# Performance work log

Measured on AMD Instinct MI355X. Metric: run time of the kernel, lower is better.

## Reference

```python
import jax, jax.numpy as jnp
from jax import lax

D_MODEL = 1024
BATCH = 1
SEQ = 16384
DEPTH = 1
DEC_BATCH = 16
DEC_SEQ = 32
PAST_LEN = 1024

CHUNK = 64
Q_BLOCK = 128

A_HEADS = 8
A_HEAD_DIM = 64
D_A = A_HEADS * A_HEAD_DIM
DECAY_LORA = 64
AAA_LORA = 64
GATE_LORA = 128
A_COLS = 3 * D_A + DECAY_LORA + AAA_LORA + GATE_LORA
A_SPLITS = (D_A, 2 * D_A, 3 * D_A, 3 * D_A + DECAY_LORA, 3 * D_A + DECAY_LORA + AAA_LORA)
LNX_EPS = A_HEAD_DIM * 1e-5

B_HEADS = 8
Q_LORA = 256
KV_LORA = 128
NOPE_DIM = 64
ROPE_DIM = 32
V_DIM = 64
D_B = B_HEADS * V_DIM
B_COLS = Q_LORA + KV_LORA + ROPE_DIM
ROPE_BASE = 10000.0
ATTN_SCALE = (NOPE_DIM + ROPE_DIM) ** -0.5
RMS_EPS = 1e-6

GATE_COLS = 2 * D_MODEL
N_IN = A_COLS + B_COLS + GATE_COLS

D_FF = -(-8 * D_MODEL // (3 * 256)) * 256
LN_EPS = 1e-5
DN_ALPHA = (2 * DEPTH) ** 0.25
DN_BETA = (8 * DEPTH) ** -0.25


def layer_norm(x, g, b):
    xf = x.astype(jnp.float32)
    mu = jnp.mean(xf, -1, keepdims=True)
    var = jnp.mean(jnp.square(xf - mu), -1, keepdims=True)
    return ((xf - mu) * lax.rsqrt(var + LN_EPS)).astype(x.dtype) * g + b


def rms_norm(x, g):
    xf = x.astype(jnp.float32)
    return (xf * lax.rsqrt(jnp.mean(xf * xf, -1, keepdims=True) + RMS_EPS)).astype(x.dtype) * g


def apply_rope(x, pos):
    half = ROPE_DIM // 2
    inv = ROPE_BASE ** (-jnp.arange(half, dtype=jnp.float32) / half)
    ang = pos.astype(jnp.float32)[:, None] * inv
    shape = (ang.shape[0],) + (1,) * (x.ndim - 3) + (half,)
    cos, sin = jnp.cos(ang).reshape(shape), jnp.sin(ang).reshape(shape)
    x1 = x[..., :half].astype(jnp.float32)
    x2 = x[..., half:].astype(jnp.float32)
    return jnp.concatenate([x1 * cos - x2 * sin, x1 * sin + x2 * cos], -1).astype(x.dtype)


def in_projection(x, w_in):
    p = x @ w_in
    return p[..., :A_COLS], p[..., A_COLS:A_COLS + B_COLS], p[..., A_COLS + B_COLS:]


def wkv_scan(r, w, k, v, aa, bb, s0):
    def step(S, inp):
        r_t, w_t, k_t, v_t, a_t, b_t = inp
        sa = jnp.einsum('bhvk,bhk->bhv', S, a_t)
        S = S * w_t[:, :, None, :] + sa[..., None] * b_t[:, :, None, :] + v_t[..., None] * k_t[:, :, None, :]
        return S, jnp.einsum('bhvk,bhk->bhv', S, r_t)
    xs = tuple(jnp.moveaxis(t, 1, 0) for t in (r, w, k, v, aa, bb))
    s_last, y = lax.scan(step, s0, xs)
    return s_last, jnp.moveaxis(y, 0, 1)


def rwkv_branch(p_a, shift_prev, wkv_prev, mu_shift, w0, w_w2, a0, w_a2, w_g2, k_k, k_a, r_k, lnx_g, lnx_b):
    B, T, _ = p_a.shape
    f32 = jnp.float32
    prev = jnp.concatenate([shift_prev.astype(p_a.dtype), p_a[:, :-1]], axis=1)
    xs = p_a + (prev - p_a) * mu_shift
    r, k, v, wd, ad, gd = jnp.split(xs, A_SPLITS, axis=-1)
    logw = -jax.nn.softplus(-(w0 + jnp.tanh(wd) @ w_w2).astype(f32)) - 0.5
    decay = jnp.exp(-jnp.exp(logw))
    a = jax.nn.sigmoid((a0 + ad @ w_a2).astype(f32))
    g = jax.nn.sigmoid(gd) @ w_g2
    heads = lambda t: t.astype(f32).reshape(B, T, A_HEADS, A_HEAD_DIM)
    kk = heads(k * k_k)
    kk = kk / jnp.maximum(jnp.linalg.norm(kk, axis=-1, keepdims=True), 1e-12)
    a_h = heads(a)
    k_h = heads(k.astype(f32) * (1.0 + (a - 1.0) * k_a.astype(f32)))
    r_h, v_h = heads(r), heads(v)
    s_last, y = wkv_scan(r_h, heads(decay), k_h, v_h, -kk, kk * a_h, wkv_prev.astype(f32))
    mu = jnp.mean(y, -1, keepdims=True)
    var = jnp.mean(jnp.square(y - mu), -1, keepdims=True)
    yn = ((y - mu) * lax.rsqrt(var + LNX_EPS)).reshape(B, T, D_A).astype(p_a.dtype) * lnx_g + lnx_b
    bonus = (jnp.sum(r_h * k_h * r_k.astype(f32), -1, keepdims=True) * v_h).reshape(B, T, D_A)
    out = (yn + bonus.astype(p_a.dtype)) * g
    return out, p_a[:, -1:], s_last.astype(wkv_prev.dtype)


def mla_project(p_b, pos, q_norm_g, w_uq, kv_norm_g):
    B, T, _ = p_b.shape
    cq = rms_norm(p_b[..., :Q_LORA], q_norm_g)
    ckv = rms_norm(p_b[..., Q_LORA:Q_LORA + KV_LORA], kv_norm_g)
    kpe = apply_rope(p_b[..., Q_LORA + KV_LORA:], pos)
    q = (cq @ w_uq).reshape(B, T, B_HEADS, NOPE_DIM + ROPE_DIM)
    return q[..., :NOPE_DIM], apply_rope(q[..., NOPE_DIM:], pos), ckv, kpe


def mla_expand(ckv, w_ukv):
    B, S, _ = ckv.shape
    kv = (ckv @ w_ukv).reshape(B, S, B_HEADS, NOPE_DIM + V_DIM)
    return kv[..., :NOPE_DIM], kv[..., NOPE_DIM:]


def attend(q_nope, q_pe, k_nope, k_pe, v, allowed):
    s = jnp.einsum('bqhd,bkhd->bhqk', q_nope, k_nope) + jnp.einsum('bqhr,bkr->bhqk', q_pe, k_pe)
    s = s.astype(jnp.float32) * ATTN_SCALE
    if allowed is not None:
        s = jnp.where(allowed, s, -jnp.inf)
    p = jax.nn.softmax(s, axis=-1).astype(v.dtype)
    return jnp.einsum('bhqk,bkhd->bqhd', p, v)


def mla_prompt_attention(q_nope, q_pe, k_nope, k_pe, v):
    B, S = q_nope.shape[:2]
    nb = S // Q_BLOCK
    blocks = lambda t: jnp.moveaxis(t.reshape((B, nb, Q_BLOCK) + t.shape[2:]), 1, 0)
    key_chunk = jnp.arange(S) // CHUNK

    def one_block(args):
        i, qn, qp = args
        q_chunk = (i * Q_BLOCK + jnp.arange(Q_BLOCK)) // CHUNK
        allowed = key_chunk[None, :] <= q_chunk[:, None]
        return attend(qn, qp, k_nope, k_pe, v, allowed)

    out = lax.map(one_block, (jnp.arange(nb), blocks(q_nope), blocks(q_pe)))
    return jnp.moveaxis(out, 0, 1).reshape(B, S, D_B)


def merge_and_channel_mix(x, y_a, y_b, g_cols, b_gate, w_o, ln1_g, ln1_b, w_gu, w_down, ln2_g, ln2_b):
    gates = jax.nn.sigmoid(g_cols + b_gate)
    m = gates[..., :D_MODEL] * y_a + gates[..., D_MODEL:] * y_b
    h = layer_norm(DN_ALPHA * x + m @ w_o, ln1_g, ln1_b)
    gu = h @ w_gu
    f = (jax.nn.silu(gu[..., :D_FF]) * gu[..., D_FF:]) @ w_down
    return layer_norm(DN_ALPHA * h + f, ln2_g, ln2_b)


def setup_inputs(seed: int = 0) -> dict:
    key = jax.random.key(seed)
    ks = iter(jax.random.split(key, 48))
    nrm = lambda shape, scale: jax.random.normal(next(ks), shape, jnp.float32) * scale
    return {
        "x_prompt": nrm((BATCH, SEQ, D_MODEL), 1.0),
        "x_sample": nrm((DEC_BATCH, DEC_SEQ, D_MODEL), 1.0),
        "cache_ckv": nrm((DEC_BATCH, PAST_LEN, KV_LORA), 1.0),
        "cache_kpe": nrm((DEC_BATCH, PAST_LEN, ROPE_DIM), 1.0),
        "state_wkv": nrm((DEC_BATCH, A_HEADS, A_HEAD_DIM, A_HEAD_DIM), 0.5),
        "state_shift": nrm((DEC_BATCH, 1, A_COLS), 1.0),
        "w_in": nrm((D_MODEL, N_IN), D_MODEL ** -0.5),
        "mu_shift": jax.random.uniform(next(ks), (A_COLS,), jnp.float32),
        "w0": nrm((D_A,), 0.5) - 0.5,
        "w_w2": nrm((DECAY_LORA, D_A), 0.1 * DECAY_LORA ** -0.5),
        "a0": nrm((D_A,), 0.5),
        "w_a2": nrm((AAA_LORA, D_A), 0.1 * AAA_LORA ** -0.5),
        "w_g2": nrm((GATE_LORA, D_A), GATE_LORA ** -0.5),
        "k_k": 0.85 + nrm((D_A,), 0.05),
        "k_a": 1.0 + nrm((D_A,), 0.05),
        "r_k": nrm((A_HEADS, A_HEAD_DIM), 0.1),
        "lnx_g": 1.0 + nrm((D_A,), 0.05),
        "lnx_b": nrm((D_A,), 0.02),
        "w_pa": nrm((D_A, D_MODEL), D_A ** -0.5),
        "q_norm_g": 1.0 + nrm((Q_LORA,), 0.05),
        "w_uq": nrm((Q_LORA, B_HEADS * (NOPE_DIM + ROPE_DIM)), Q_LORA ** -0.5),
        "kv_norm_g": 1.0 + nrm((KV_LORA,), 0.05),
        "w_ukv": nrm((KV_LORA, B_HEADS * (NOPE_DIM + V_DIM)), KV_LORA ** -0.5),
        "w_pb": nrm((D_B, D_MODEL), D_B ** -0.5),
        "b_gate": nrm((GATE_COLS,), 0.01),
        "w_o": nrm((D_MODEL, D_MODEL), DN_BETA * D_MODEL ** -0.5),
        "ln1_g": 1.0 + nrm((D_MODEL,), 0.05),
        "ln1_b": nrm((D_MODEL,), 0.02),
        "w_gu": nrm((D_MODEL, 2 * D_FF), D_MODEL ** -0.5),
        "w_down": nrm((D_FF, D_MODEL), DN_BETA * D_FF ** -0.5),
        "ln2_g": 1.0 + nrm((D_MODEL,), 0.05),
        "ln2_b": nrm((D_MODEL,), 0.02),
    }


def reference(x_prompt, x_sample, cache_ckv, cache_kpe, state_wkv, state_shift,
              w_in, mu_shift, w0, w_w2, a0, w_a2, w_g2, k_k, k_a, r_k, lnx_g, lnx_b, w_pa,
              q_norm_g, w_uq, kv_norm_g, w_ukv, w_pb,
              b_gate, w_o, ln1_g, ln1_b, w_gu, w_down, ln2_g, ln2_b):
    rwkv_w = (mu_shift, w0, w_w2, a0, w_a2, w_g2, k_k, k_a, r_k, lnx_g, lnx_b)
    tail_w = (b_gate, w_o, ln1_g, ln1_b, w_gu, w_down, ln2_g, ln2_b)

    y_prompt = x_prompt
    ckv_p = kpe_p = wkv_p = shift_p = None
    for _ in range(DEPTH):
        Bp, Tp, _ = y_prompt.shape
        pa, pb, pg = in_projection(y_prompt, w_in)
        shift0 = jnp.zeros((Bp, 1, A_COLS), y_prompt.dtype)
        wkv0 = jnp.zeros((Bp, A_HEADS, A_HEAD_DIM, A_HEAD_DIM), y_prompt.dtype)
        ya_p, shift_p, wkv_p = rwkv_branch(pa, shift0, wkv0, *rwkv_w)
        pos_p = jnp.arange(Tp)
        qn, qp, ckv_p, kpe_p = mla_project(pb, pos_p, q_norm_g, w_uq, kv_norm_g)
        kn, vv = mla_expand(ckv_p, w_ukv)
        yb_p = mla_prompt_attention(qn, qp, kn, kpe_p, vv)
        y_prompt = merge_and_channel_mix(y_prompt, ya_p @ w_pa, yb_p @ w_pb, pg, *tail_w)

    y_sample = x_sample
    ckv_s = kpe_s = wkv_s = shift_s = None
    for _ in range(DEPTH):
        Bs, Ts, _ = y_sample.shape
        pa, pb, pg = in_projection(y_sample, w_in)
        ya_s, shift_s, wkv_s = rwkv_branch(pa, state_shift, state_wkv, *rwkv_w)
        pos_s = PAST_LEN + jnp.arange(Ts)
        qn, qp, ckv_s, kpe_s = mla_project(pb, pos_s, q_norm_g, w_uq, kv_norm_g)
        ckv_all = jnp.concatenate([cache_ckv.astype(ckv_s.dtype), ckv_s], axis=1)
        kpe_all = jnp.concatenate([cache_kpe.astype(kpe_s.dtype), kpe_s], axis=1)
        kn, vv = mla_expand(ckv_all, w_ukv)
        yb_s = attend(qn, qp, kn, kpe_all, vv, None).reshape(Bs, Ts, D_B)
        y_sample = merge_and_channel_mix(y_sample, ya_s @ w_pa, yb_s @ w_pb, pg, *tail_w)

    return (y_prompt, y_sample, ckv_p, kpe_p, wkv_p, shift_p, ckv_s, kpe_s, wkv_s, shift_s)
```

## Files before the change

kernel.hip:

```cpp
#include <hip/hip_runtime.h>
#include <hip/hip_cooperative_groups.h>
#include <cstdio>
#include <cstdint>
namespace cg = cooperative_groups;


#ifndef PROBE_DUP
#define PROBE_DUP -1
#endif
#ifndef MULTI_LAUNCH
#define MULTI_LAUNCH 0
#endif

#define DI __device__ __forceinline__
typedef unsigned short bf16_t;
typedef short bf16x8 __attribute__((ext_vector_type(8)));
typedef short s16x4 __attribute__((ext_vector_type(4)));
typedef float f32x16 __attribute__((ext_vector_type(16)));
typedef float f32x4 __attribute__((ext_vector_type(4)));
typedef float f32x2 __attribute__((ext_vector_type(2)));
typedef unsigned u32x4 __attribute__((ext_vector_type(4)));
typedef unsigned u32x2 __attribute__((ext_vector_type(2)));
typedef __bf16 bf2_t __attribute__((ext_vector_type(2)));

// ... 14 lines not shown
constexpr size_t O_WO = O_WPB + al256(1024 * 512 * 2);
constexpr size_t O_WGU = O_WO + al256(1024 * 1024 * 2);
constexpr size_t O_WDN = O_WGU + al256((size_t)5632 * 1024 * 2);
constexpr size_t O_WW2 = O_WDN + al256((size_t)1024 * 2816 * 2);
constexpr size_t O_WA2 = O_WW2 + al256(512 * 64 * 2);
constexpr size_t O_WG2 = O_WA2 + al256(512 * 64 * 2);
constexpr size_t O_ROPE = O_WG2 + al256(512 * 128 * 2);
constexpr size_t O_CTR = O_ROPE + al256((size_t)NT * 32 * 4);
constexpr size_t O_PAB = O_CTR + 16384;
constexpr size_t SZ_T512 = (size_t)NT * 512 * 2;
constexpr size_t O_SIN = O_PAB + al256((size_t)NT * PABC * 2);
constexpr size_t O_G = O_SIN + 6 * SZ_T512;
constexpr size_t O_RK = O_G + SZ_T512;
constexpr size_t O_KNB = O_RK + al256((size_t)NT * 8 * 4);
constexpr size_t O_KPEB = O_KNB + al256((size_t)8 * NKVP * 64 * 2);
constexpr int SCC = 4, SCL = NP / SCC;
constexpr size_t O_GH = O_KPEB + al256((size_t)NKVP * 32 * 2);
constexpr size_t O_SST = O_GH + 2 * (size_t)8 * SCC * 4096 * 4;
constexpr size_t WS_END = O_SST + (size_t)SCC * 8 * 4096 * 2;
constexpr size_t O_Y = O_PAB;
constexpr size_t O_E = O_Y + SZ_T512;
constexpr size_t O_YB = O_Y + (size_t)NT * 512 * 4;
constexpr size_t O_YA = O_YB + SZ_T512;
constexpr size_t O_H = O_PAB;
constexpr size_t O_M = O_SIN;
constexpr size_t O_Z = O_SIN + (size_t)NT * 1024 * 2;
constexpr size_t O_Z2 = O_PAB + (size_t)NT * 1024 * 2;
constexpr size_t O_ACT = O_SIN;
constexpr size_t OO_XB = 0;
constexpr size_t OO_Q = 0;
constexpr size_t OO_VT = (size_t)NT * 768 * 2;
constexpr size_t F_Y = 0, F_CKVP = (size_t)NT * 1024, F_KPEP = F_CKVP + (size_t)NP * 128, F_WKVP = F_KPEP + (size_t)NP * 32,
                 F_SHP = F_WKVP + 32768, F_CKVS = F_SHP + 1792, F_KPES = F_CKVS + (size_t)NS * 128, F_WKVS = F_KPES + (size_t)NS * 32,
                 F_SHS = F_WKVS + (size_t)DB * 32768;

constexpr int LDS_CTRL = 3 * 49152;
constexpr int LDS_BYTES = LDS_CTRL + 256;
constexpr int NTHREADS = 512;

struct Params {
  const float* in[32];
  float* out;
  unsigned char* ws;
};

DI int tidx() { int t = threadIdx.x; asm volatile("" : "+v"(t)); return t; }
// ... 45 lines not shown
  const int nblk = N >> 5, nitem = (K >> 6) * nblk;
  for (int item = gw; item < nitem; item += ngw) {
    const int kb = item / nblk, nb = item - kb * nblk, k0 = kb * 64, n0 = nb * 32;
#pragma unroll 8
    for (int i = 0; i < 32; ++i) { const int kk = 2 * i + (lane >> 5); scr[kk * 33 + (lane & 31)] = W[(size_t)(k0 + kk) * N + n0 + (lane & 31)]; }
    asm volatile("s_waitcnt lgkmcnt(0)" ::: "memory");
    const int c = lane & 7;
#pragma unroll
    for (int j = 0; j < 4; ++j) {
      const int nl = (lane >> 3) + 8 * j;
      const float* sp = scr + (8 * c) * 33 + nl;
      float f[8];
#pragma unroll
      for (int q = 0; q < 8; ++q) f[q] = sp[q * 33];
      int row = n0 + nl;
      if (mode == 1) { const int nt = row >= DFF ? 1 : 0, jj = row - nt * DFF; row = 128 * (jj >> 6) + 64 * ((jj & 63) >> 5) + 32 * nt + (jj & 31); }
      *(u32x4*)(WT + (size_t)row * K + k0 + 8 * c) = pack8(f);
    }
    asm volatile("s_waitcnt lgkmcnt(0)" ::: "memory");
  }
}
DI void conv_x(const Params& p, bf16_t* XB, int gtid, int gsz) {
  for (int id = gtid; id < NT * 128; id += gsz) {
    const int t = id >> 7, c = (id & 127) * 8;
    const float* src = xrow(p, t) + c;
    f32x4 a = *(const f32x4*)src, b = *(const f32x4*)(src + 4);
    float f[8] = {a[0], a[1], a[2], a[3], b[0], b[1], b[2], b[3]};
    *(u32x4*)(XB + (size_t)t * DM + c) = pack8(f);
  }
}
DI void phase0(const Params& p, unsigned char* lds) {
// ... 29 lines not shown
  for (int id = gtid; id < DB * PAST * 4; id += gsz) {
    const int row = id >> 2, ch = id & 3, b = row >> 10, j = row & 1023;
    const float* src = p.in[3] + (size_t)row * 32 + ch * 8;
    f32x4 a = *(const f32x4*)src, c = *(const f32x4*)(src + 4);
    float f[8] = {a[0], a[1], a[2], a[3], c[0], c[1], c[2], c[3]};
    *(u32x4*)(kpeb + (size_t)(NP + b * SKV + j) * 32 + ch * 8) = pack8(f);
  }
  bf16_t* knb = (bf16_t*)(ws + O_KNB);
  for (int id = gtid; id < 64 * 32; id += gsz) kpeb[(size_t)NKV * 32 + id] = 0;
  for (int id = gtid; id < 8 * 64 * 64; id += gsz) {
    const int h = id >> 12, rem = id & 4095;
    knb[((size_t)h * NKVP + NKV) * 64 + rem] = 0;
  }
}

template <int TM, int TN, bool ZERO = true>
DI void gemm_mainloop(const bf16_t* __restrict__ A, int lda, const bf16_t* __restrict__ Bt, int ldb, int K, int m0, int n0, int nmax,
                      f32x16 (&acc)[TM][TN], unsigned char* lds) {
  constexpr int BM = 128 * TM, BN = 64 * TN, AG = BM / 64, BG = BN / 64, NLD = AG + BG;
  constexpr int ABYTES = BM * 128, STAGE = (BM + BN) * 128;
  static_assert(3 * STAGE <= LDS_CTRL, "lds");
  const int tid = tidx(), wave = __builtin_amdgcn_readfirstlane(tid >> 6), lane = tid & 63, r = lane & 31, h = lane >> 5, wm = wave & 3, wn = wave >> 2;
  const int lrow = lane >> 3, lpos = lane & 7;
  const bf16_t* ap[AG]; const bf16_t* bp[BG];
#pragma unroll
  for (int i = 0; i < AG; ++i) { const int row = (wave * AG + i) * 8 + lrow, c = lpos ^ ((row >> 1) & 7); ap[i] = A + (size_t)(m0 + row) * lda + c * 8; }
#pragma unroll
  for (int i = 0; i < BG; ++i) { const int row = (wave * BG + i) * 8 + lrow, c = lpos ^ ((row >> 1) & 7); int br = n0 + row; br = br < nmax ? br : nmax - 1; bp[i] = Bt + (size_t)br * ldb + c * 8; }
  if (ZERO) {
#pragma unroll
    for (int tm = 0; tm < TM; ++tm)
#pragma unroll
      for (int tn = 0; tn < TN; ++tn)
#pragma unroll
        for (int i = 0; i < 16; ++i) acc[tm][tn][i] = 0.f;
  }
  auto issue = [&](int kt, int stage) {
    unsigned char* sb = lds + stage * STAGE;
#pragma unroll
    for (int i = 0; i < AG; ++i) __builtin_amdgcn_global_load_lds((const unsigned*)(ap[i] + kt * 64), (unsigned*)(sb + (wave * AG + i) * 1024), 16, 0, 0);
#pragma unroll
    for (int i = 0; i < BG; ++i) __builtin_amdgcn_global_load_lds((const unsigned*)(bp[i] + kt * 64), (unsigned*)(sb + ABYTES + (wave * BG + i) * 1024), 16, 0, 0);
  };
  const int swz = (r >> 1) & 7;
  int koff[4];
#pragma unroll
  for (int ks = 0; ks < 4; ++ks) koff[ks] = ((ks * 2 + h) ^ swz) * 16;
  const int a_rd = (wm * 32 * TM + r) * 128, b_rd = ABYTES + (wn * 32 * TN + r) * 128;
  const int nk = K >> 6;
  asm volatile("s_waitcnt vmcnt(0)" ::: "memory");
  issue(0, 0);
  issue(1, 1);
  for (int kt = 0; kt < nk; ++kt) {
    if (kt + 1 < nk) asm volatile("s_waitcnt vmcnt(%0)" ::"n"(NLD) : "memory");
    else asm volatile("s_waitcnt vmcnt(0)" ::: "memory");
    asm volatile("s_waitcnt lgkmcnt(0)" ::: "memory");
    __builtin_amdgcn_s_barrier();
    if (kt + 2 < nk) issue(kt + 2, (kt + 2) % 3);
    const unsigned char* cur = lds + (kt % 3) * STAGE;
#pragma unroll
    for (int ks = 0; ks < 4; ++ks) {
      bf16x8 af[TM], bfr[TN];
#pragma unroll
      for (int tm = 0; tm < TM; ++tm) af[tm] = *(const bf16x8*)(cur + a_rd + tm * 4096 + koff[ks]);
#pragma unroll
      for (int tn = 0; tn < TN; ++tn) bfr[tn] = *(const bf16x8*)(cur + b_rd + tn * 4096 + koff[ks]);
#pragma unroll
      for (int tm = 0; tm < TM; ++tm)
#pragma unroll
        for (int tn = 0; tn < TN; ++tn) acc[tm][tn] = MFMA32(bfr[tn], af[tm], acc[tm][tn]);
    }
  }
  asm volatile("s_waitcnt lgkmcnt(0)" ::: "memory");
  __builtin_amdgcn_s_barrier();
// ... 356 lines not shown
    f32x4 a = *(const f32x4*)src, d = *(const f32x4*)(src + 4);
    float f[8] = {a[0], a[1], a[2], a[3], d[0], d[1], d[2], d[3]};
    *(u32x4*)(lds + L2_CKV + row * 272 + c * 2) = pack8(f);
  }
  __syncthreads();
  kv_expand(p, lds, wave, lane, NP + b * SKV + j0);
  __syncthreads();
}

DI void phase2(const Params& p, unsigned char* lds) {
  constexpr int NTT = NT / 32, NCT = DB * PAST / 32;
  {
    bf16_t* vT = (bf16_t*)((unsigned char*)p.out + OO_VT);
    for (int id = blockIdx.x * NTHREADS + tidx(); id < 8 * 64 * 64; id += gridDim.x * NTHREADS) vT[(size_t)(id >> 6) * NKVP + NKV + (id & 63)] = 0;
  }
  for (int it = blockIdx.x; it < NTT; it += gridDim.x) p2_token_tile_a(p, lds, it);
  for (int it = blockIdx.x; it < NTT + NCT; it += gridDim.x) {
    if (it < NTT) p2_token_tile_b(p, lds, it); else p2_cache_tile(p, lds, it - NTT);
  }
}

constexpr int AT_KSTRIDE = 208, AT_VSTRIDE = 136, AT_KBYTES = 64 * AT_KSTRIDE, AT_STAGE = AT_KBYTES + 64 * AT_VSTRIDE;

DI void attn_item(const Params& p, unsigned char* lds, int hd, int qtok0, int nact, int slot0, int ntiles, int nvalid, bool causal) {
  const int tid = tidx(), wave = __builtin_amdgcn_readfirstlane(tid >> 6), lane = tid & 63, r = lane & 31, h = lane >> 5;
  const bf16_t* Q = (const bf16_t*)((const unsigned char*)p.out + OO_Q);
  const bf16_t* knb = (const bf16_t*)(p.ws + O_KNB) + (size_t)hd * NKVP * 64;
  const bf16_t* kpeb = (const bf16_t*)(p.ws + O_KPEB);
  const bf16_t* vT = (const bf16_t*)((const unsigned char*)p.out + OO_VT) + (size_t)hd * 64 * NKVP;
  bf16_t* YB = (bf16_t*)(p.ws + O_YB);
  const bool active = wave < nact;
  const int qtok = qtok0 + 32 * wave;
  const int wlim = !active ? 0 : (causal ? (qtok >> 6) + 1 : ntiles);
  bf16x8 qf[6];
  if (active) {
#pragma unroll
    for (int ks = 0; ks < 6; ++ks) qf[ks] = *(const bf16x8*)(Q + (size_t)(qtok + r) * 768 + 96 * hd + ks * 16 + h * 8);
  } else {
#pragma unroll
    for (int ks = 0; ks < 6; ++ks) qf[ks] = (bf16x8){0, 0, 0, 0, 0, 0, 0, 0};
  }
  f32x16 o0, o1;
#pragma unroll
  for (int i = 0; i < 16; ++i) { o0[i] = 0.f; o1[i] = 0.f; }
  float mrun = -1e30f, lsum = 0.f;
  const int k_key = tid >> 3, k_ch = tid & 7;
  const int pe_key = (tid & 255) >> 2, pe_ch = tid & 3;
  const int v_dim = tid >> 3, v_ch = tid & 7;
  u32x4 rk, rpe, rv;
  auto gload = [&](int kt) {
    const int s = slot0 + kt * 64;
    rk = *(const u32x4*)(knb + (size_t)(s + k_key) * 64 + k_ch * 8);
    if (tid < 256) rpe = *(const u32x4*)(kpeb + (size_t)(s + pe_key) * 32 + pe_ch * 8);
    rv = *(const u32x4*)(vT + (size_t)v_dim * NKVP + s + v_ch * 8);
  };
  auto lstore = [&](int buf) {
    unsigned char* b = lds + buf * AT_STAGE;
    *(u32x4*)(b + k_key * AT_KSTRIDE + k_ch * 16) = rk;
    if (tid < 256) *(u32x4*)(b + pe_key * AT_KSTRIDE + 128 + pe_ch * 16) = rpe;
    u32x2 lo = {rv[0], rv[1]}, hi = {rv[2], rv[3]};
    *(u32x2*)(b + AT_KBYTES + v_dim * AT_VSTRIDE + v_ch * 16) = lo;
    *(u32x2*)(b + AT_KBYTES + v_dim * AT_VSTRIDE + v_ch * 16 + 8) = hi;
  };
  gload(0); lstore(0);
  __syncthreads();
  for (int kt = 0; kt < ntiles; ++kt) {
    const bool more = kt + 1 < ntiles;
    if (more) gload(kt + 1);
    if (kt < wlim) {
      const unsigned char* kb = lds + (kt & 1) * AT_STAGE;
      const unsigned char* vb = kb + AT_KBYTES;
      f32x16 s0, s1;
#pragma unroll
      for (int i = 0; i < 16; ++i) { s0[i] = 0.f; s1[i] = 0.f; }
#pragma unroll
      for (int ks = 0; ks < 6; ++ks) {
        const bf16x8 a0 = *(const bf16x8*)(kb + r * AT_KSTRIDE + ks * 32 + h * 16);
        const bf16x8 a1 = *(const bf16x8*)(kb + (32 + r) * AT_KSTRIDE + ks * 32 + h * 16);
        s0 = MFMA32(a0, qf[ks], s0);
        s1 = MFMA32(a1, qf[ks], s1);
      }
      if (kt * 64 + 64 > nvalid) {
#pragma unroll
        for (int i = 0; i < 16; ++i) {
          const int key = kt * 64 + crow(i, h);
          if (key >= nvalid) s0[i] = -1e30f;
          if (key + 32 >= nvalid) s1[i] = -1e30f;
        }
      }
      float mx = s0[0];
#pragma unroll
      for (int i = 1; i < 16; ++i) mx = fmaxf(mx, s0[i]);
#pragma unroll
      for (int i = 0; i < 16; ++i) mx = fmaxf(mx, s1[i]);
      mx = fmaxf(mx, __shfl_xor(mx, 32));
      const float mnew = fmaxf(mrun, mx);
      const float alpha = __builtin_amdgcn_exp2f(mrun - mnew);
      mrun = mnew;
      float rs = 0.f;
#pragma unroll
      for (int i = 0; i < 16; ++i) { s0[i] = __builtin_amdgcn_exp2f(s0[i] - mnew); rs += s0[i]; }
#pragma unroll
      for (int i = 0; i < 16; ++i) { s1[i] = __builtin_amdgcn_exp2f(s1[i] - mnew); rs += s1[i]; }
      lsum = lsum * alpha + rs;
#pragma unroll
      for (int i = 0; i < 16; ++i) { o0[i] *= alpha; o1[i] *= alpha; }
#pragma unroll
      for (int mt = 0; mt < 2; ++mt)
#pragma unroll
        for (int s = 0; s < 2; ++s) {
          const f32x16& sv = mt ? s1 : s0;
          u32x4 pw;
          pw[0] = pk2(sv[8 * s], sv[8 * s + 1]); pw[1] = pk2(sv[8 * s + 2], sv[8 * s + 3]);
          pw[2] = pk2(sv[8 * s + 4], sv[8 * s + 5]); pw[3] = pk2(sv[8 * s + 6], sv[8 * s + 7]);
          const bf16x8 pb = __builtin_bit_cast(bf16x8, pw);
          const int kbase = mt * 32 + 16 * s + 4 * h;
          {
            const s16x4 lo = *(const s16x4*)(vb + r * AT_VSTRIDE + kbase * 2);
            const s16x4 hi = *(const s16x4*)(vb + r * AT_VSTRIDE + (kbase + 8) * 2);
            const bf16x8 av = __builtin_shufflevector(lo, hi, 0, 1, 2, 3, 4, 5, 6, 7);
            o0 = MFMA32(av, pb, o0);
// ... 14 lines not shown
    const float inv = 1.f / lt;
    bf16_t* dst = YB + (size_t)(qtok + r) * 512 + hd * 64;
#pragma unroll
    for (int g = 0; g < 4; ++g) {
      u32x2 a, b;
      a[0] = pk2(o0[4 * g] * inv, o0[4 * g + 1] * inv); a[1] = pk2(o0[4 * g + 2] * inv, o0[4 * g + 3] * inv);
      b[0] = pk2(o1[4 * g] * inv, o1[4 * g + 1] * inv); b[1] = pk2(o1[4 * g + 2] * inv, o1[4 * g + 3] * inv);
      *(u32x2*)(dst + 8 * g + 4 * h) = a;
      *(u32x2*)(dst + 32 + 8 * g + 4 * h) = b;
    }
  }
}

constexpr int SC_TOK = 32, SC_ARR = SC_TOK * 64 * 4, SC_STAGE = 5 * SC_ARR + SC_TOK * 32 * 4;
static_assert(2 * SC_STAGE <= LDS_BYTES, "lds scan");
DI void scan_job(const Params& p, unsigned char* lds, int head, int rowgrp, int tok0, int nsteps, int init_mode  ,
                 const float* init  , bool use_v, bf16_t* Y  , float* state_out  ) {
  const int tid = tidx(), wave = __builtin_amdgcn_readfirstlane(tid >> 6), lane = tid & 63;
  const bf16_t* SR = (const bf16_t*)(p.ws + O_SIN);
  const bf16_t* SK = SR + (size_t)NT * 512; const bf16_t* SV = SK + (size_t)NT * 512; const bf16_t* SA = SV + (size_t)NT * 512; const bf16_t* SB = SA + (size_t)NT * 512;
  const _Float16* SW = (const _Float16*)(SB + (size_t)NT * 512);
  u32x4 rg[3];
  auto gload = [&](int c) {
    const int tb = tok0 + c * SC_TOK;
#pragma unroll
    for (int i = 0; i < 3; ++i) {
      const int L = tid + NTHREADS * i;
      if (L < 1280) {
        const int arr = L >> 8, tok = (L & 255) >> 3, ch = L & 7;
        const bf16_t* base = arr == 0 ? SA : arr == 1 ? SB : arr == 2 ? (const bf16_t*)SW : arr == 3 ? SK : SR;
        rg[i] = *(const u32x4*)(base + (size_t)(tb + tok) * 512 + head * 64 + ch * 8);
      } else if (L < 1408) {
// ... 27 lines not shown
        if (!use_v) {
#pragma unroll
          for (int j = 0; j < 8; ++j) f[j] = 0.f;
        }
        float* d = (float*)(b + 5 * SC_ARR + tok * 128 + hf * 32);
        *(f32x4*)d = (f32x4){f[0], f[1], f[2], f[3]};
        *(f32x4*)(d + 4) = (f32x4){f[4], f[5], f[6], f[7]};
      }
    }
  };
  const int rl = lane >> 4, c = lane & 15;
  const int vrow = rowgrp * 32 + 4 * wave + rl;
  f32x4 s = {0.f, 0.f, 0.f, 0.f};
  if (init_mode == 1) s = *(const f32x4*)(init + vrow * 64 + 4 * c);
  if (init_mode == 2) { s[0] = (4 * c == vrow) ? 1.f : 0.f; s[1] = (4 * c + 1 == vrow) ? 1.f : 0.f; s[2] = (4 * c + 2 == vrow) ? 1.f : 0.f; s[3] = (4 * c + 3 == vrow) ? 1.f : 0.f; }
  gload(0); lstore(0);
  __syncthreads();
  const int nch = nsteps / SC_TOK;
  for (int ci = 0; ci < nch; ++ci) {
    const bool more = ci + 1 < nch;
    if (more) gload(ci + 1);
    {
      const unsigned char* b = lds + (ci & 1) * SC_STAGE + c * 16;
      const unsigned char* bv = lds + (ci & 1) * SC_STAGE + 5 * SC_ARR + (4 * wave + rl) * 4;
      bf16_t* yp = Y + (size_t)(tok0 + ci * SC_TOK + c) * 512 + head * 64 + vrow;
      f32x4 A4[3], B4[3], W4[3], K4[3], R4[3]; float V1[3];
#define SC_LOAD(slot, t)                                                                                          \
      { A4[slot] = *(const f32x4*)(b + 0 * SC_ARR + (t) * 256); B4[slot] = *(const f32x4*)(b + 1 * SC_ARR + (t) * 256);    \
        W4[slot] = *(const f32x4*)(b + 2 * SC_ARR + (t) * 256); K4[slot] = *(const f32x4*)(b + 3 * SC_ARR + (t) * 256);    \
        R4[slot] = *(const f32x4*)(b + 4 * SC_ARR + (t) * 256); V1[slot] = *(const float*)(bv + (t) * 128); }
      SC_LOAD(0, 0) SC_LOAD(1, 1)
      float ysel = 0.f;
#pragma unroll
      for (int t = 0; t < SC_TOK; ++t) {
        if (t + 2 < SC_TOK) SC_LOAD((t + 2) % 3, t + 2)
        const f32x4 a4 = A4[t % 3], b4 = B4[t % 3], w4 = W4[t % 3], k4 = K4[t % 3], r4 = R4[t % 3];
        const float vv = V1[t % 3];
        const f32x4 vk = vv * k4;
        float sa = (s[0] * a4[0] + s[2] * a4[2]) + (s[1] * a4[1] + s[3] * a4[3]);
        sa = dpp_sum16(sa);
        s = s * w4 + (sa * b4 + vk);
        float y = (s[0] * r4[0] + s[2] * r4[2]) + (s[1] * r4[1] + s[3] * r4[3]);
        y = dpp_sum16(y);
        ysel = (c == (t & 15)) ? y : ysel;
        if ((t & 15) == 15) yp[(size_t)(t - 15) * 512] = f2bf(ysel);
      }
#undef SC_LOAD
    }
    if (more) lstore((ci + 1) & 1);
    __syncthreads();
  }
  *(f32x4*)(state_out + vrow * 64 + 4 * c) = s;
}

constexpr int Q_PSCAN = 8 * (2 + 4 * (SCC - 1)), Q_PATT = 512, Q_SATT = 128, Q_SSCAN = 256, Q_TOTAL = Q_PSCAN + Q_PATT + Q_SATT + Q_SSCAN;
DI void phase3(const Params& p, unsigned char* lds) {
  volatile int* s_itemp = (volatile int*)(lds + LDS_CTRL);
  unsigned* ctr = (unsigned*)(p.ws + O_CTR);
  float* Gb = (float*)(p.ws + O_GH);
  float* Hb = Gb + (size_t)8 * SCC * 4096;
  bf16_t* Y = (bf16_t*)(p.ws + O_Y);
  bf16_t* E = (bf16_t*)(p.ws + O_E);
  for (;;) {
    if (tidx() == 0) *s_itemp = (int)atomicAdd(ctr, 1u);
    __syncthreads();
    const int item = *s_itemp;
    __syncthreads();
    if (item >= Q_TOTAL) break;
    if (item < Q_PSCAN) {
      const int hd = item / (2 + 4 * (SCC - 1)), j = item % (2 + 4 * (SCC - 1));
      if (j < 2) scan_job(p, lds, hd, j, 0, SCL, 0, nullptr, true, Y, Hb + ((size_t)hd * SCC) * 4096);
      else {
        const int jj = j - 2, c = 1 + jj / 4, k = jj % 4;
        if (k < 2) scan_job(p, lds, hd, k, c * SCL, SCL, 0, nullptr, true, Y, Hb + ((size_t)hd * SCC + c) * 4096);
        else scan_job(p, lds, hd, k - 2, c * SCL, SCL, 2, nullptr, false, E, Gb + ((size_t)hd * SCC + c) * 4096);
      }
    } else if (item < Q_PSCAN + Q_PATT) {
      const int k = item - Q_PSCAN, qb = 63 - (k >> 3), hd = k & 7;
      attn_item(p, lds, hd, qb * 256, 8, 0, qb * 4 + 4, (qb * 4 + 4) * 64, true);
    } else if (item < Q_PSCAN + Q_PATT + Q_SATT) {
      const int k = item - Q_PSCAN - Q_PATT, b = k >> 3, hd = k & 7;
      attn_item(p, lds, hd, NP + b * 32, 1, NP + b * SKV, 17, SKV, false);
    } else {
      const int k = item - Q_PSCAN - Q_PATT - Q_SATT, b = k >> 4, hd = (k & 15) >> 1, rg = k & 1;
      scan_job(p, lds, hd, rg, NP + b * 32, 32, 1, p.in[4] + ((size_t)b * 8 + hd) * 4096, true, Y, p.out + F_WKVS + ((size_t)b * 8 + hd) * 4096);
    }
  }
}

DI void phase3b(const Params& p, unsigned char* lds) {
  if (blockIdx.x >= 8) return;
  const int hd = blockIdx.x, tid = tidx();
  const float* Gb = (const float*)(p.ws + O_GH);
  const float* Hb = Gb + (size_t)8 * SCC * 4096;
  bf16_t* SST = (bf16_t*)(p.ws + O_SST);
  float* S = (float*)lds;
  float* Gs = S + 64 * 65;
  const int v = tid >> 3, k0 = (tid & 7) * 8;
  float cur[8];
#pragma unroll
  for (int j = 0; j < 8; ++j) cur[j] = Hb[((size_t)hd * SCC) * 4096 + v * 64 + k0 + j];
  for (int c = 1; c < SCC; ++c) {
    __syncthreads();
#pragma unroll
    for (int j = 0; j < 8; ++j) { S[v * 65 + k0 + j] = cur[j]; Gs[v * 64 + k0 + j] = Gb[((size_t)hd * SCC + c) * 4096 + v * 64 + k0 + j]; }
    *(u32x4*)(SST + ((size_t)c * 8 + hd) * 4096 + v * 64 + k0) = pack8(cur);
    __syncthreads();
    float o[8];
#pragma unroll
    for (int j = 0; j < 8; ++j) o[j] = Hb[((size_t)hd * SCC + c) * 4096 + v * 64 + k0 + j];
// ... 4 lines not shown
      o[4] += sv * g1[0]; o[5] += sv * g1[1]; o[6] += sv * g1[2]; o[7] += sv * g1[3];
    }
#pragma unroll
    for (int j = 0; j < 8; ++j) cur[j] = o[j];
  }
  float* dst = p.out + F_WKVP + (size_t)hd * 4096 + v * 64 + k0;
  *(f32x4*)dst = (f32x4){cur[0], cur[1], cur[2], cur[3]};
  *(f32x4*)(dst + 4) = (f32x4){cur[4], cur[5], cur[6], cur[7]};
}

DI void phase4a(const Params& p) {
  const int tid = tidx(), lane = tid & 63, r = lane & 31, hh = lane >> 5;
  const int gw = (blockIdx.x * NTHREADS + tid) >> 6, ngw = (gridDim.x * NTHREADS) >> 6;
  const bf16_t* Y = (const bf16_t*)(p.ws + O_Y);
  const bf16_t* E = (const bf16_t*)(p.ws + O_E);
  const bf16_t* SST = (const bf16_t*)(p.ws + O_SST);
  const bf16_t* SV = (const bf16_t*)(p.ws + O_SIN) + 2 * (size_t)NT * 512;
  const bf16_t* G = (const bf16_t*)(p.ws + O_G);
  const float* RK = (const float*)(p.ws + O_RK);
  bf16_t* YA = (bf16_t*)(p.ws + O_YA);
  for (int task = gw; task < (NT / 32) * 8; task += ngw) {
    const int tile = task >> 3, hd = task & 7, t0 = tile * 32, t = t0 + r;
    f32x16 acc[2];
#pragma unroll
    for (int i = 0; i < 16; ++i) { acc[0][i] = 0.f; acc[1][i] = 0.f; }
    const int c = t0 < NP ? t0 / SCL : 0;
    if (c >= 1) {
      const bf16_t* sst = SST + ((size_t)c * 8 + hd) * 4096;
#pragma unroll
      for (int ks = 0; ks < 4; ++ks) {
        const bf16x8 bv = *(const bf16x8*)(E + (size_t)t * 512 + hd * 64 + ks * 16 + hh * 8);
// ... 147 lines not shown
    for (int j = 0; j < 2; ++j) {
      const int c = 8 * lane + 512 * j;
      const f32x4 g0 = *(const f32x4*)(g + c), g1 = *(const f32x4*)(g + c + 4), b0 = *(const f32x4*)(b + c), b1 = *(const f32x4*)(b + c + 4);
      float o[8];
#pragma unroll
      for (int q = 0; q < 4; ++q) { o[q] = v[8 * j + q] * rstd * g0[q] + b0[q]; o[4 + q] = v[8 * j + 4 + q] * rstd * g1[q] + b1[q]; }
      if (OUT_BF16) *(u32x4*)(dst16 + (size_t)t * DM + c) = pack8(o);
      else { *(f32x4*)(dst32 + (size_t)t * DM + c) = (f32x4){o[0], o[1], o[2], o[3]}; *(f32x4*)(dst32 + (size_t)t * DM + c + 4) = (f32x4){o[4], o[5], o[6], o[7]}; }
    }
  }
}

DI void phase6(const Params& p, unsigned char* lds) {
  const bf16_t* H = (const bf16_t*)(p.ws + O_H);
  bf16_t* ACT = (bf16_t*)(p.ws + O_ACT);
  constexpr int NMT = NT / 256, NNT = 5632 / 128;
  TileIter ti; ti.init(NMT, NNT);
  int tmi, tni;
  while (ti.next(tmi, tni)) {
    const int m0 = tmi * 256, n0 = tni * 128;
    f32x16 acc[2][2];
    gemm_mainloop<2, 2>(H, DM, (const bf16_t*)(p.ws + O_WGU), DM, DM, m0, n0, 5632, acc, lds);
    epilogue_bf16<2, 2, 64>(acc, lds, ACT, DFF, m0, tni * 64, DFF, [&](int tm, int, int g, int, int) {
      f32x4 o;
#pragma unroll
      for (int j = 0; j < 4; ++j) { const float gte = acc[tm][0][4 * g + j], up = acc[tm][1][4 * g + j]; o[j] = gte * sigmoidf_(gte) * up; }
      return o;
    });
  }
}
template <int TM>
DI void p7_tile(const Params& p, unsigned char* lds, int m0, int n0) {
  const bf16_t* H = (const bf16_t*)(p.ws + O_H);
  const bf16_t* ACT = (const bf16_t*)(p.ws + O_ACT);
  bf16_t* Z2 = (bf16_t*)(p.ws + O_Z2);
  f32x16 acc[TM][2];
  gemm_mainloop<TM, 2>(ACT, DFF, (const bf16_t*)(p.ws + O_WDN), DFF, DFF, m0, n0, 1024, acc, lds);
  epilogue_bf16<TM, 2, 128>(acc, lds, Z2, DM, m0, n0, DM, [&](int tm, int tn, int g, int rowl, int coll) {
    const u32x2 hv = *(const u32x2*)(H + (size_t)(m0 + rowl) * DM + n0 + coll);
    const f32x4 hf = {__uint_as_float(hv[0] << 16), __uint_as_float(hv[0] & 0xffff0000u), __uint_as_float(hv[1] << 16), __uint_as_float(hv[1] & 0xffff0000u)};
    return hf * DN_ALPHA + acc4(acc[tm][tn], g);
// ... 122 lines not shown
```

Before: 1.847 ms.

## Fuse dual RWKV scans, widen SwiGLU tiles, dynamic phase-2 scheduling, lazy softmax rescale

Several unrelated changes land together. The chunked RWKV prompt scan now uses 8 chunks and runs the state scan and the identity-init transfer scan in one pass, and its scratch moves into the output buffer. Phase 2 now pulls token and cache tiles from an atomic work counter instead of a static split. The gate/up GEMM uses 256-wide N tiles with a 2-stage pipeline, which needs a new weight row permutation. Attention now rescales its running softmax maximum only when a wave's block maximum drifts past a threshold, cutting exp and multiply work but risking numerical range issues.

```diff
diff --git a/kernel.hip b/kernel.hip
--- a/kernel.hip
+++ b/kernel.hip
@@ -52,10 +52,8 @@
 constexpr size_t O_RK = O_G + SZ_T512;
 constexpr size_t O_KNB = O_RK + al256((size_t)NT * 8 * 4);
 constexpr size_t O_KPEB = O_KNB + al256((size_t)8 * NKVP * 64 * 2);
-constexpr int SCC = 4, SCL = NP / SCC;
-constexpr size_t O_GH = O_KPEB + al256((size_t)NKVP * 32 * 2);
-constexpr size_t O_SST = O_GH + 2 * (size_t)8 * SCC * 4096 * 4;
-constexpr size_t WS_END = O_SST + (size_t)SCC * 8 * 4096 * 2;
+constexpr int SCC = 8, SCL = NP / SCC;
+constexpr size_t WS_END = O_KPEB + al256((size_t)NKVP * 32 * 2);
 constexpr size_t O_Y = O_PAB;
 constexpr size_t O_E = O_Y + SZ_T512;
 constexpr size_t O_YB = O_Y + (size_t)NT * 512 * 4;
@@ -68,6 +66,9 @@
 constexpr size_t OO_XB = 0;
 constexpr size_t OO_Q = 0;
 constexpr size_t OO_VT = (size_t)NT * 768 * 2;
+constexpr size_t OO_GH = OO_VT + (size_t)8 * 64 * NKVP * 2;
+constexpr size_t OO_SST = OO_GH + 2 * (size_t)8 * SCC * 4096 * 4;
+static_assert(OO_SST + (size_t)SCC * 8 * 4096 * 2 <= (size_t)NT * 1024 * 4, "d_out scratch");
 constexpr size_t F_Y = 0, F_CKVP = (size_t)NT * 1024, F_KPEP = F_CKVP + (size_t)NP * 128, F_WKVP = F_KPEP + (size_t)NP * 32,
                  F_SHP = F_WKVP + 32768, F_CKVS = F_SHP + 1792, F_KPES = F_CKVS + (size_t)NS * 128, F_WKVS = F_KPES + (size_t)NS * 32,
                  F_SHS = F_WKVS + (size_t)DB * 32768;
@@ -143,7 +144,7 @@
 #pragma unroll
       for (int q = 0; q < 8; ++q) f[q] = sp[q * 33];
       int row = n0 + nl;
-      if (mode == 1) { const int nt = row >= DFF ? 1 : 0, jj = row - nt * DFF; row = 128 * (jj >> 6) + 64 * ((jj & 63) >> 5) + 32 * nt + (jj & 31); }
+      if (mode == 1) { const int nt = row >= DFF ? 1 : 0, jj = row - nt * DFF; row = 256 * (jj >> 7) + 128 * ((jj & 127) >> 6) + 32 * (2 * ((jj & 63) >> 5) + nt) + (jj & 31); }
       *(u32x4*)(WT + (size_t)row * K + k0 + 8 * c) = pack8(f);
     }
     asm volatile("s_waitcnt lgkmcnt(0)" ::: "memory");
@@ -203,12 +204,12 @@
   }
 }
 
-template <int TM, int TN, bool ZERO = true>
+template <int TM, int TN, bool ZERO = true, int NST = 3>
 DI void gemm_mainloop(const bf16_t* __restrict__ A, int lda, const bf16_t* __restrict__ Bt, int ldb, int K, int m0, int n0, int nmax,
                       f32x16 (&acc)[TM][TN], unsigned char* lds) {
   constexpr int BM = 128 * TM, BN = 64 * TN, AG = BM / 64, BG = BN / 64, NLD = AG + BG;
   constexpr int ABYTES = BM * 128, STAGE = (BM + BN) * 128;
-  static_assert(3 * STAGE <= LDS_CTRL, "lds");
+  static_assert(NST * STAGE <= LDS_CTRL && (NST == 2 || NST == 3), "lds");
   const int tid = tidx(), wave = __builtin_amdgcn_readfirstlane(tid >> 6), lane = tid & 63, r = lane & 31, h = lane >> 5, wm = wave & 3, wn = wave >> 2;
   const int lrow = lane >> 3, lpos = lane & 7;
   const bf16_t* ap[AG]; const bf16_t* bp[BG];
@@ -239,14 +240,15 @@
   const int nk = K >> 6;
   asm volatile("s_waitcnt vmcnt(0)" ::: "memory");
   issue(0, 0);
-  issue(1, 1);
+  if (NST == 3) issue(1, 1);
   for (int kt = 0; kt < nk; ++kt) {
-    if (kt + 1 < nk) asm volatile("s_waitcnt vmcnt(%0)" ::"n"(NLD) : "memory");
+    if (NST == 3 && kt + 1 < nk) asm volatile("s_waitcnt vmcnt(%0)" ::"n"(NLD) : "memory");
     else asm volatile("s_waitcnt vmcnt(0)" ::: "memory");
     asm volatile("s_waitcnt lgkmcnt(0)" ::: "memory");
     __builtin_amdgcn_s_barrier();
-    if (kt + 2 < nk) issue(kt + 2, (kt + 2) % 3);
-    const unsigned char* cur = lds + (kt % 3) * STAGE;
+    if (NST == 3) { if (kt + 2 < nk) issue(kt + 2, (kt + 2) % 3); }
+    else { if (kt + 1 < nk) issue(kt + 1, (kt + 1) & 1); }
+    const unsigned char* cur = lds + (kt % NST) * STAGE;
 #pragma unroll
     for (int ks = 0; ks < 4; ++ks) {
       bf16x8 af[TM], bfr[TN];
@@ -633,9 +635,17 @@
     bf16_t* vT = (bf16_t*)((unsigned char*)p.out + OO_VT);
     for (int id = blockIdx.x * NTHREADS + tidx(); id < 8 * 64 * 64; id += gridDim.x * NTHREADS) vT[(size_t)(id >> 6) * NKVP + NKV + (id & 63)] = 0;
   }
-  for (int it = blockIdx.x; it < NTT; it += gridDim.x) p2_token_tile_a(p, lds, it);
-  for (int it = blockIdx.x; it < NTT + NCT; it += gridDim.x) {
-    if (it < NTT) p2_token_tile_b(p, lds, it); else p2_cache_tile(p, lds, it - NTT);
+  unsigned* ctr2 = (unsigned*)(p.ws + O_CTR) + 16;
+  volatile int* s_itemp = (volatile int*)(lds + LDS_CTRL);
+  for (;;) {
+    if (tidx() == 0) *s_itemp = (int)atomicAdd(ctr2, 1u);
+    __syncthreads();
+    const int item = *s_itemp;
+    __syncthreads();
+    if (item >= 2 * NTT + NCT) break;
+    if (item < NTT) p2_token_tile_b(p, lds, item);
+    else if (item < 2 * NTT) p2_token_tile_a(p, lds, item - NTT);
+    else p2_cache_tile(p, lds, item - 2 * NTT);
   }
 }
 
@@ -662,7 +672,7 @@
   f32x16 o0, o1;
 #pragma unroll
   for (int i = 0; i < 16; ++i) { o0[i] = 0.f; o1[i] = 0.f; }
-  float mrun = -1e30f, lsum = 0.f;
+  float mrun = 0.f, lsum = 0.f;
   const int k_key = tid >> 3, k_ch = tid & 7;
   const int pe_key = (tid & 255) >> 2, pe_ch = tid & 3;
   const int v_dim = tid >> 3, v_ch = tid & 7;
@@ -690,8 +700,9 @@
       const unsigned char* kb = lds + (kt & 1) * AT_STAGE;
       const unsigned char* vb = kb + AT_KBYTES;
       f32x16 s0, s1;
-#pragma unroll
-      for (int i = 0; i < 16; ++i) { s0[i] = 0.f; s1[i] = 0.f; }
+      const float nm = -mrun;
+#pragma unroll
+      for (int i = 0; i < 16; ++i) { s0[i] = nm; s1[i] = nm; }
 #pragma unroll
       for (int ks = 0; ks < 6; ++ks) {
         const bf16x8 a0 = *(const bf16x8*)(kb + r * AT_KSTRIDE + ks * 32 + h * 16);
@@ -713,17 +724,20 @@
 #pragma unroll
       for (int i = 0; i < 16; ++i) mx = fmaxf(mx, s1[i]);
       mx = fmaxf(mx, __shfl_xor(mx, 32));
-      const float mnew = fmaxf(mrun, mx);
-      const float alpha = __builtin_amdgcn_exp2f(mrun - mnew);
-      mrun = mnew;
+      const bool far = fabsf(mx) > 20.f && mx > -1e29f;
+      if (__builtin_amdgcn_ballot_w64(far) != 0ull) {
+        const float delta = far ? mx : 0.f;
+        const float alpha = __builtin_amdgcn_exp2f(-delta);
+        mrun += delta; lsum *= alpha;
+#pragma unroll
+        for (int i = 0; i < 16; ++i) { o0[i] *= alpha; o1[i] *= alpha; s0[i] -= delta; s1[i] -= delta; }
+      }
       float rs = 0.f;
 #pragma unroll
-      for (int i = 0; i < 16; ++i) { s0[i] = __builtin_amdgcn_exp2f(s0[i] - mnew); rs += s0[i]; }
-#pragma unroll
-      for (int i = 0; i < 16; ++i) { s1[i] = __builtin_amdgcn_exp2f(s1[i] - mnew); rs += s1[i]; }
-      lsum = lsum * alpha + rs;
-#pragma unroll
-      for (int i = 0; i < 16; ++i) { o0[i] *= alpha; o1[i] *= alpha; }
+      for (int i = 0; i < 16; ++i) { s0[i] = __builtin_amdgcn_exp2f(s0[i]); rs += s0[i]; }
+#pragma unroll
+      for (int i = 0; i < 16; ++i) { s1[i] = __builtin_amdgcn_exp2f(s1[i]); rs += s1[i]; }
+      lsum += rs;
 #pragma unroll
       for (int mt = 0; mt < 2; ++mt)
 #pragma unroll
@@ -768,8 +782,9 @@
 
 constexpr int SC_TOK = 32, SC_ARR = SC_TOK * 64 * 4, SC_STAGE = 5 * SC_ARR + SC_TOK * 32 * 4;
 static_assert(2 * SC_STAGE <= LDS_BYTES, "lds scan");
+template <bool DUAL>
 DI void scan_job(const Params& p, unsigned char* lds, int head, int rowgrp, int tok0, int nsteps, int init_mode  ,
-                 const float* init  , bool use_v, bf16_t* Y  , float* state_out  ) {
+                 const float* init  , bool use_v, bf16_t* Y  , float* state_out  , bf16_t* Y2 = nullptr, float* state2 = nullptr) {
   const int tid = tidx(), wave = __builtin_amdgcn_readfirstlane(tid >> 6), lane = tid & 63;
   const bf16_t* SR = (const bf16_t*)(p.ws + O_SIN);
   const bf16_t* SK = SR + (size_t)NT * 512; const bf16_t* SV = SK + (size_t)NT * 512; const bf16_t* SA = SV + (size_t)NT * 512; const bf16_t* SB = SA + (size_t)NT * 512;
@@ -827,6 +842,7 @@
   f32x4 s = {0.f, 0.f, 0.f, 0.f};
   if (init_mode == 1) s = *(const f32x4*)(init + vrow * 64 + 4 * c);
   if (init_mode == 2) { s[0] = (4 * c == vrow) ? 1.f : 0.f; s[1] = (4 * c + 1 == vrow) ? 1.f : 0.f; s[2] = (4 * c + 2 == vrow) ? 1.f : 0.f; s[3] = (4 * c + 3 == vrow) ? 1.f : 0.f; }
+  f32x4 s2 = {(4 * c == vrow) ? 1.f : 0.f, (4 * c + 1 == vrow) ? 1.f : 0.f, (4 * c + 2 == vrow) ? 1.f : 0.f, (4 * c + 3 == vrow) ? 1.f : 0.f};
   gload(0); lstore(0);
   __syncthreads();
   const int nch = nsteps / SC_TOK;
@@ -837,13 +853,14 @@
       const unsigned char* b = lds + (ci & 1) * SC_STAGE + c * 16;
       const unsigned char* bv = lds + (ci & 1) * SC_STAGE + 5 * SC_ARR + (4 * wave + rl) * 4;
       bf16_t* yp = Y + (size_t)(tok0 + ci * SC_TOK + c) * 512 + head * 64 + vrow;
+      bf16_t* yp2 = DUAL ? Y2 + (size_t)(tok0 + ci * SC_TOK + c) * 512 + head * 64 + vrow : nullptr;
       f32x4 A4[3], B4[3], W4[3], K4[3], R4[3]; float V1[3];
 #define SC_LOAD(slot, t)                                                                                          \
       { A4[slot] = *(const f32x4*)(b + 0 * SC_ARR + (t) * 256); B4[slot] = *(const f32x4*)(b + 1 * SC_ARR + (t) * 256);    \
         W4[slot] = *(const f32x4*)(b + 2 * SC_ARR + (t) * 256); K4[slot] = *(const f32x4*)(b + 3 * SC_ARR + (t) * 256);    \
         R4[slot] = *(const f32x4*)(b + 4 * SC_ARR + (t) * 256); V1[slot] = *(const float*)(bv + (t) * 128); }
       SC_LOAD(0, 0) SC_LOAD(1, 1)
-      float ysel = 0.f;
+      float ysel = 0.f, ysel2 = 0.f;
 #pragma unroll
       for (int t = 0; t < SC_TOK; ++t) {
         if (t + 2 < SC_TOK) SC_LOAD((t + 2) % 3, t + 2)
@@ -857,6 +874,15 @@
         y = dpp_sum16(y);
         ysel = (c == (t & 15)) ? y : ysel;
         if ((t & 15) == 15) yp[(size_t)(t - 15) * 512] = f2bf(ysel);
+        if (DUAL) {
+          float sb = (s2[0] * a4[0] + s2[2] * a4[2]) + (s2[1] * a4[1] + s2[3] * a4[3]);
+          sb = dpp_sum16(sb);
+          s2 = s2 * w4 + sb * b4;
+          float y2 = (s2[0] * r4[0] + s2[2] * r4[2]) + (s2[1] * r4[1] + s2[3] * r4[3]);
+          y2 = dpp_sum16(y2);
+          ysel2 = (c == (t & 15)) ? y2 : ysel2;
+          if ((t & 15) == 15) yp2[(size_t)(t - 15) * 512] = f2bf(ysel2);
+        }
       }
 #undef SC_LOAD
     }
@@ -864,13 +890,14 @@
     __syncthreads();
   }
   *(f32x4*)(state_out + vrow * 64 + 4 * c) = s;
-}
-
-constexpr int Q_PSCAN = 8 * (2 + 4 * (SCC - 1)), Q_PATT = 512, Q_SATT = 128, Q_SSCAN = 256, Q_TOTAL = Q_PSCAN + Q_PATT + Q_SATT + Q_SSCAN;
+  if (DUAL) *(f32x4*)(state2 + vrow * 64 + 4 * c) = s2;
+}
+
+constexpr int Q_PSCAN = 8 * (2 + 2 * (SCC - 1)), Q_PATT = 512, Q_SATT = 128, Q_SSCAN = 256, Q_TOTAL = Q_PSCAN + Q_PATT + Q_SATT + Q_SSCAN;
 DI void phase3(const Params& p, unsigned char* lds) {
   volatile int* s_itemp = (volatile int*)(lds + LDS_CTRL);
   unsigned* ctr = (unsigned*)(p.ws + O_CTR);
-  float* Gb = (float*)(p.ws + O_GH);
+  float* Gb = (float*)((unsigned char*)p.out + OO_GH);
   float* Hb = Gb + (size_t)8 * SCC * 4096;
   bf16_t* Y = (bf16_t*)(p.ws + O_Y);
   bf16_t* E = (bf16_t*)(p.ws + O_E);
@@ -881,12 +908,11 @@
     __syncthreads();
     if (item >= Q_TOTAL) break;
     if (item < Q_PSCAN) {
-      const int hd = item / (2 + 4 * (SCC - 1)), j = item % (2 + 4 * (SCC - 1));
-      if (j < 2) scan_job(p, lds, hd, j, 0, SCL, 0, nullptr, true, Y, Hb + ((size_t)hd * SCC) * 4096);
+      const int hd = item / (2 + 2 * (SCC - 1)), j = item % (2 + 2 * (SCC - 1));
+      if (j < 2) scan_job<false>(p, lds, hd, j, 0, SCL, 0, nullptr, true, Y, Hb + ((size_t)hd * SCC) * 4096);
       else {
-        const int jj = j - 2, c = 1 + jj / 4, k = jj % 4;
-        if (k < 2) scan_job(p, lds, hd, k, c * SCL, SCL, 0, nullptr, true, Y, Hb + ((size_t)hd * SCC + c) * 4096);
-        else scan_job(p, lds, hd, k - 2, c * SCL, SCL, 2, nullptr, false, E, Gb + ((size_t)hd * SCC + c) * 4096);
+        const int jj = j - 2, c = 1 + (jj >> 1), k = jj & 1;
+        scan_job<true>(p, lds, hd, k, c * SCL, SCL, 0, nullptr, true, Y, Hb + ((size_t)hd * SCC + c) * 4096, E, Gb + ((size_t)hd * SCC + c) * 4096);
       }
     } else if (item < Q_PSCAN + Q_PATT) {
       const int k = item - Q_PSCAN, qb = 63 - (k >> 3), hd = k & 7;
@@ -896,7 +922,7 @@
       attn_item(p, lds, hd, NP + b * 32, 1, NP + b * SKV, 17, SKV, false);
     } else {
       const int k = item - Q_PSCAN - Q_PATT - Q_SATT, b = k >> 4, hd = (k & 15) >> 1, rg = k & 1;
-      scan_job(p, lds, hd, rg, NP + b * 32, 32, 1, p.in[4] + ((size_t)b * 8 + hd) * 4096, true, Y, p.out + F_WKVS + ((size_t)b * 8 + hd) * 4096);
+      scan_job<false>(p, lds, hd, rg, NP + b * 32, 32, 1, p.in[4] + ((size_t)b * 8 + hd) * 4096, true, Y, p.out + F_WKVS + ((size_t)b * 8 + hd) * 4096);
     }
   }
 }
@@ -904,9 +930,9 @@
 DI void phase3b(const Params& p, unsigned char* lds) {
   if (blockIdx.x >= 8) return;
   const int hd = blockIdx.x, tid = tidx();
-  const float* Gb = (const float*)(p.ws + O_GH);
+  const float* Gb = (const float*)((unsigned char*)p.out + OO_GH);
   const float* Hb = Gb + (size_t)8 * SCC * 4096;
-  bf16_t* SST = (bf16_t*)(p.ws + O_SST);
+  bf16_t* SST = (bf16_t*)((unsigned char*)p.out + OO_SST);
   float* S = (float*)lds;
   float* Gs = S + 64 * 65;
   const int v = tid >> 3, k0 = (tid & 7) * 8;
@@ -941,7 +967,7 @@
   const int gw = (blockIdx.x * NTHREADS + tid) >> 6, ngw = (gridDim.x * NTHREADS) >> 6;
   const bf16_t* Y = (const bf16_t*)(p.ws + O_Y);
   const bf16_t* E = (const bf16_t*)(p.ws + O_E);
-  const bf16_t* SST = (const bf16_t*)(p.ws + O_SST);
+  const bf16_t* SST = (const bf16_t*)((unsigned char*)p.out + OO_SST);
   const bf16_t* SV = (const bf16_t*)(p.ws + O_SIN) + 2 * (size_t)NT * 512;
   const bf16_t* G = (const bf16_t*)(p.ws + O_G);
   const float* RK = (const float*)(p.ws + O_RK);
@@ -1119,17 +1145,17 @@
 DI void phase6(const Params& p, unsigned char* lds) {
   const bf16_t* H = (const bf16_t*)(p.ws + O_H);
   bf16_t* ACT = (bf16_t*)(p.ws + O_ACT);
-  constexpr int NMT = NT / 256, NNT = 5632 / 128;
+  constexpr int NMT = NT / 256, NNT = 5632 / 256;
   TileIter ti; ti.init(NMT, NNT);
   int tmi, tni;
   while (ti.next(tmi, tni)) {
-    const int m0 = tmi * 256, n0 = tni * 128;
-    f32x16 acc[2][2];
-    gemm_mainloop<2, 2>(H, DM, (const bf16_t*)(p.ws + O_WGU), DM, DM, m0, n0, 5632, acc, lds);
-    epilogue_bf16<2, 2, 64>(acc, lds, ACT, DFF, m0, tni * 64, DFF, [&](int tm, int, int g, int, int) {
+    const int m0 = tmi * 256, n0 = tni * 256;
+    f32x16 acc[2][4];
+    gemm_mainloop<2, 4, true, 2>(H, DM, (const bf16_t*)(p.ws + O_WGU), DM, DM, m0, n0, 5632, acc, lds);
+    epilogue_bf16<2, 4, 128>(acc, lds, ACT, DFF, m0, tni * 128, DFF, [&](int tm, int q, int g, int, int) {
       f32x4 o;
 #pragma unroll
-      for (int j = 0; j < 4; ++j) { const float gte = acc[tm][0][4 * g + j], up = acc[tm][1][4 * g + j]; o[j] = gte * sigmoidf_(gte) * up; }
+      for (int j = 0; j < 4; ++j) { const float gte = acc[tm][2 * q][4 * g + j], up = acc[tm][2 * q + 1][4 * g + j]; o[j] = gte * sigmoidf_(gte) * up; }
       return o;
     });
   }
```

Result: faster. 1.741 ms (-5.8%).
